# Performance work log

Measured on AMD Instinct MI355X. Metric: run time of the kernel, lower is better.

Reference implementation:

```python
import math
import jax, jax.numpy as jnp
from jax import lax

D_MODEL = 1024
BATCH = 4
SEQ = 8192
DEPTH = 4

MIX_WIDTH = 2 * D_MODEL
N_GROUPS = 4
GROUP_WIDTH = MIX_WIDTH // N_GROUPS
N_IN_SPLITS = 10
IN_WIDTH = N_IN_SPLITS * GROUP_WIDTH
EPS = 1e-6
S5_CH = 16
S5_GROUPS = GROUP_WIDTH // S5_CH
S5_STATE = 64
S5_DT_MIN = 1e-3
S5_DT_MAX = 1e-1
DA_HEADS = 4
DA_HEAD_DIM = GROUP_WIDTH // DA_HEADS // 2
DA_V_DIM = 2 * DA_HEAD_DIM
ROPE_THETA = 500000.0
ROPE_DIMS = DA_HEAD_DIM // 4
Q_BLOCK = 128
LRU_BLOCKS = 8
LRU_BLOCK_DIM = GROUP_WIDTH // LRU_BLOCKS
LRU_C = 8.0
CONV_WIDTH = 4
MEM_TOKENS = 256
MEM_HEADS = 4
MEM_HEAD_DIM = GROUP_WIDTH // MEM_HEADS


F32 = jnp.float32


def rms_norm(x, g):
    xf = x.astype(F32)
    y = xf * lax.rsqrt(jnp.mean(xf * xf, axis=-1, keepdims=True) + EPS)
    return (y * g.astype(F32)).astype(x.dtype)


def rope_partial(x, cos, sin):
    xf = x.astype(F32)
    half = ROPE_DIMS // 2
    x1, x2, xp = xf[..., :half], xf[..., half:ROPE_DIMS], xf[..., ROPE_DIMS:]
    out = jnp.concatenate([x1 * cos - x2 * sin, x2 * cos + x1 * sin, xp], axis=-1)
    return out.astype(x.dtype)


def s5_mixer(u, lam_re, lam_im, log_dt, b_re, b_im, c_re, c_im, d_skip, w_glu):
    B, L, _ = u.shape
    uf = u.astype(F32).reshape(B, L, S5_GROUPS, S5_CH)
    dt = jnp.exp(log_dt.astype(F32))[:, None]
    lr, li = lam_re.astype(F32), lam_im.astype(F32)
    mag = jnp.exp(lr * dt)
    abar_re = mag * jnp.cos(li * dt)
    abar_im = mag * jnp.sin(li * dt)
    den = lr * lr + li * li
    nr, ni = abar_re - 1.0, abar_im
    f_re = (nr * lr + ni * li) / den
    f_im = (ni * lr - nr * li) / den
    br, bi = b_re.astype(F32), b_im.astype(F32)
    bb_re = f_re[..., None] * br - f_im[..., None] * bi
    bb_im = f_re[..., None] * bi + f_im[..., None] * br
    bu_re = jnp.einsum('blgh,gph->blgp', uf, bb_re)
    bu_im = jnp.einsum('blgh,gph->blgp', uf, bb_im)
    a_re = jnp.broadcast_to(abar_re, bu_re.shape)
    a_im = jnp.broadcast_to(abar_im, bu_im.shape)

    def combine(e1, e2):
        a1r, a1i, b1r, b1i = e1
        a2r, a2i, b2r, b2i = e2
        return (a2r * a1r - a2i * a1i,
                a2r * a1i + a2i * a1r,
                a2r * b1r - a2i * b1i + b2r,
                a2r * b1i + a2i * b1r + b2i)

    _, _, xr, xi = lax.associative_scan(combine, (a_re, a_im, bu_re, bu_im), axis=1)
    y = (jnp.einsum('blgp,ghp->blgh', xr, c_re.astype(F32))
         - jnp.einsum('blgp,ghp->blgh', xi, c_im.astype(F32))
         + d_skip.astype(F32) * uf)
    y = jax.nn.gelu(y.reshape(B, L, GROUP_WIDTH)).astype(u.dtype)
    ga, gb = jnp.split(y @ w_glu, 2, axis=-1)
    return ga * jax.nn.sigmoid(gb)


def diff_attention(q, k, v, lam):
    B, L = q.shape[:2]
    nb = L // Q_BLOCK
    scale = DA_HEAD_DIM ** -0.5
    k1, k2 = k[..., 0, :], k[..., 1, :]
    qb = (q * scale).reshape(B, nb, Q_BLOCK, DA_HEADS, 2, DA_HEAD_DIM)
    qb = jnp.moveaxis(qb, 1, 0)
    kpos = jnp.arange(L)

    def block(args):
        qblk, i = args
        qpos = i * Q_BLOCK + jnp.arange(Q_BLOCK)
        mask = kpos[None, :] <= qpos[:, None]
        s1 = jnp.einsum('bqhd,bkhd->bhqk', qblk[..., 0, :], k1).astype(F32)
        s2 = jnp.einsum('bqhd,bkhd->bhqk', qblk[..., 1, :], k2).astype(F32)
        s1 = jnp.where(mask, s1, -1e30)
        s2 = jnp.where(mask, s2, -1e30)
        p = jax.nn.softmax(s1, axis=-1) - lam * jax.nn.softmax(s2, axis=-1)
        return jnp.einsum('bhqk,bkhd->bqhd', p.astype(v.dtype), v)

    out = lax.map(block, (qb, jnp.arange(nb)))
    return jnp.moveaxis(out, 0, 1).reshape(B, L, DA_HEADS, DA_V_DIM)


def rglru_mixer(x, conv_w, conv_b, w_a, b_a, w_x, b_x, lam):
    B, L, W = x.shape
    xc = lax.conv_general_dilated(
        x, conv_w[:, None, :], window_strides=(1,), padding=((CONV_WIDTH - 1, 0),),
        dimension_numbers=('NWC', 'WIO', 'NWC'), feature_group_count=W) + conv_b
    xf = xc.astype(F32)
    xb = xf.reshape(B, L, LRU_BLOCKS, LRU_BLOCK_DIM)
    r = jax.nn.sigmoid(jnp.einsum('blni,nij->blnj', xb, w_a.astype(F32)).reshape(B, L, W)
                       + b_a.astype(F32))
    i = jax.nn.sigmoid(jnp.einsum('blni,nij->blnj', xb, w_x.astype(F32)).reshape(B, L, W)
                       + b_x.astype(F32))
    log_a = -LRU_C * r * jax.nn.softplus(-lam.astype(F32))
    a = jnp.exp(log_a)
    mult = jnp.sqrt(-jnp.expm1(2.0 * log_a))
    b = mult * (i * xf)

    def combine(e1, e2):
        a1, b1 = e1
        a2, b2 = e2
        return a2 * a1, a2 * b1 + b2

    _, h = lax.associative_scan(combine, (a, b), axis=1)
    return h.astype(x.dtype)


def memory_attention(q, mem_n, w_mem_kv):
    B, L = q.shape[:2]
    k, v = jnp.split(mem_n @ w_mem_kv, 2, axis=-1)
    k = k.reshape(B, -1, MEM_HEADS, MEM_HEAD_DIM)
    v = v.reshape(B, -1, MEM_HEADS, MEM_HEAD_DIM)
    qh = q.reshape(B, L, MEM_HEADS, MEM_HEAD_DIM)
    s = jnp.einsum('blhd,bmhd->bhlm', qh, k).astype(F32) * (MEM_HEAD_DIM ** -0.5)
    p = jax.nn.softmax(s, axis=-1)
    return jnp.einsum('bhlm,bmhd->blhd', p.astype(v.dtype), v).reshape(B, L, GROUP_WIDTH)


def setup_inputs(seed: int = 0) -> dict:
    key = jax.random.key(seed)
    ks = jax.random.split(key, 32)

    def nrm(k, shape, scale):
        return jax.random.normal(k, shape, F32) * scale

    x = nrm(ks[0], (BATCH, SEQ, D_MODEL), 1.0)
    mem = nrm(ks[1], (BATCH, MEM_TOKENS, D_MODEL), 1.0)
    positions = jnp.broadcast_to(jnp.arange(SEQ, dtype=jnp.int32)[None, :], (BATCH, SEQ))
    norm_g = 1.0 + nrm(ks[2], (DEPTH, D_MODEL), 0.02)
    w_in = nrm(ks[3], (DEPTH, D_MODEL, IN_WIDTH), D_MODEL ** -0.5)
    w_out = nrm(ks[4], (DEPTH, MIX_WIDTH, D_MODEL), MIX_WIDTH ** -0.5)
    n = jnp.arange(S5_STATE, dtype=F32)
    s5_lambda_re = -0.5 + nrm(ks[5], (DEPTH, S5_GROUPS, S5_STATE), 0.01)
    s5_lambda_im = math.pi * n + nrm(ks[6], (DEPTH, S5_GROUPS, S5_STATE), 0.01)
    s5_log_dt = jax.random.uniform(ks[7], (DEPTH, S5_GROUPS), F32,
                                   math.log(S5_DT_MIN), math.log(S5_DT_MAX))
    bscale = (2.0 * S5_CH) ** -0.5
    cscale = (2.0 * S5_STATE) ** -0.5
    s5_b_re = nrm(ks[8], (DEPTH, S5_GROUPS, S5_STATE, S5_CH), bscale)
    s5_b_im = nrm(ks[9], (DEPTH, S5_GROUPS, S5_STATE, S5_CH), bscale)
    s5_c_re = nrm(ks[10], (DEPTH, S5_GROUPS, S5_CH, S5_STATE), cscale)
    s5_c_im = nrm(ks[11], (DEPTH, S5_GROUPS, S5_CH, S5_STATE), cscale)
    s5_d = nrm(ks[12], (DEPTH, S5_GROUPS, S5_CH), 1.0)
    s5_w_glu = nrm(ks[13], (DEPTH, GROUP_WIDTH, 2 * GROUP_WIDTH), GROUP_WIDTH ** -0.5)
    da_lambda_q1 = nrm(ks[14], (DEPTH, DA_HEAD_DIM), 0.1)
    da_lambda_k1 = nrm(ks[15], (DEPTH, DA_HEAD_DIM), 0.1)
    da_lambda_q2 = nrm(ks[16], (DEPTH, DA_HEAD_DIM), 0.1)
    da_lambda_k2 = nrm(ks[17], (DEPTH, DA_HEAD_DIM), 0.1)
    da_subln_g = 1.0 + nrm(ks[18], (DEPTH, DA_V_DIM), 0.02)
    lru_conv_w = nrm(ks[19], (DEPTH, CONV_WIDTH, GROUP_WIDTH), CONV_WIDTH ** -0.5)
    lru_conv_b = nrm(ks[20], (DEPTH, GROUP_WIDTH), 0.01)
    lru_w_a = nrm(ks[21], (DEPTH, LRU_BLOCKS, LRU_BLOCK_DIM, LRU_BLOCK_DIM), LRU_BLOCK_DIM ** -0.5)
    lru_b_a = nrm(ks[22], (DEPTH, GROUP_WIDTH), 0.01)
    lru_w_x = nrm(ks[23], (DEPTH, LRU_BLOCKS, LRU_BLOCK_DIM, LRU_BLOCK_DIM), LRU_BLOCK_DIM ** -0.5)
    lru_b_x = nrm(ks[24], (DEPTH, GROUP_WIDTH), 0.01)
    ua = jax.random.uniform(ks[25], (DEPTH, GROUP_WIDTH), F32, 0.9, 0.999)
    sa = ua ** (1.0 / LRU_C)
    lru_lambda = jnp.log(sa) - jnp.log1p(-sa)
    mem_norm_g = 1.0 + nrm(ks[26], (DEPTH, D_MODEL), 0.02)
    w_mem_kv = nrm(ks[27], (DEPTH, D_MODEL, 2 * GROUP_WIDTH), D_MODEL ** -0.5)
    final_norm_g = 1.0 + nrm(ks[28], (D_MODEL,), 0.02)
    return {"x": x, "mem": mem, "positions": positions, "norm_g": norm_g,
            "w_in": w_in, "w_out": w_out,
            "s5_lambda_re": s5_lambda_re, "s5_lambda_im": s5_lambda_im, "s5_log_dt": s5_log_dt,
            "s5_b_re": s5_b_re, "s5_b_im": s5_b_im, "s5_c_re": s5_c_re, "s5_c_im": s5_c_im,
            "s5_d": s5_d, "s5_w_glu": s5_w_glu,
            "da_lambda_q1": da_lambda_q1, "da_lambda_k1": da_lambda_k1,
            "da_lambda_q2": da_lambda_q2, "da_lambda_k2": da_lambda_k2, "da_subln_g": da_subln_g,
            "lru_conv_w": lru_conv_w, "lru_conv_b": lru_conv_b, "lru_w_a": lru_w_a,
            "lru_b_a": lru_b_a, "lru_w_x": lru_w_x, "lru_b_x": lru_b_x, "lru_lambda": lru_lambda,
            "mem_norm_g": mem_norm_g, "w_mem_kv": w_mem_kv, "final_norm_g": final_norm_g}


def reference(x, mem, positions, norm_g, w_in, w_out,
              s5_lambda_re, s5_lambda_im, s5_log_dt, s5_b_re, s5_b_im, s5_c_re, s5_c_im,
              s5_d, s5_w_glu,
              da_lambda_q1, da_lambda_k1, da_lambda_q2, da_lambda_k2, da_subln_g,
              lru_conv_w, lru_conv_b, lru_w_a, lru_b_a, lru_w_x, lru_b_x, lru_lambda,
              mem_norm_g, w_mem_kv, final_norm_g):
    B, L, _ = x.shape
    inv_freq = ROPE_THETA ** (-jnp.arange(0, ROPE_DIMS, 2, dtype=F32) / ROPE_DIMS)
    ang = positions.astype(F32)[..., None] * inv_freq
    cos = jnp.cos(ang)[:, :, None, None, :]
    sin = jnp.sin(ang)[:, :, None, None, :]

# ... rest of the reference not shown
```

## Files before the change

### kernel.hip

```cpp
#include <hip/hip_runtime.h>
#include <hip/hip_cooperative_groups.h>
#include <cstdio>
namespace cg = cooperative_groups;

typedef unsigned short bf16_t;
typedef __attribute__((ext_vector_type(8))) short bf16x8;
typedef __attribute__((ext_vector_type(4))) short s16x4;
typedef __attribute__((ext_vector_type(4))) float f32x4;

#define DI __device__ __forceinline__
#define MFMA16(a, b, c) __builtin_amdgcn_mfma_f32_16x16x32_bf16((a), (b), (c), 0, 0, 0)

constexpr int NT = 32768;
constexpr int SEQ = 8192;
constexpr int PW = 4608;
constexpr int C_AU = 0, C_AG = 512, C_Q = 1024, C_K = 1536, C_BG = 2048, C_CX = 2560, C_CG = 3072, C_MQ = 3584, C_MG = 4096;
constexpr int LDS_BYTES = 73728 + 64;

struct Params {
  const float *x, *mem; const int* pos;
  const float *norm_g, *w_in, *w_out, *s5_lre, *s5_lim, *s5_logdt, *s5_bre, *s5_bim, *s5_cre, *s5_cim, *s5_d, *s5_wglu;
  const float *da_q1, *da_k1, *da_q2, *da_k2, *da_g;
  const float *conv_w, *conv_b, *lru_wa, *lru_ba, *lru_wx, *lru_bx, *lru_lam, *memng, *w_memkv, *fng;
  float* out;
  bf16_t *proj, *vt, *xb, *wt_in, *wt_out, *wt_glu, *wt_mem, *memn, *memk, *memvt;
  float *rowss, *ropetab, *s5par, *s5st, *lrust, *lamv;
  bf16_t* s5bt;
  unsigned* ctr;
  unsigned* bar;
};

typedef __bf16 bf2_t __attribute__((ext_vector_type(2)));
typedef float f2_t __attribute__((ext_vector_type(2)));
DI unsigned pack2(float a, float b) { f2_t v = {a, b}; return __builtin_bit_cast(unsigned, __builtin_convertvector(v, bf2_t)); }
DI bf16_t f2bf(float x) { return (bf16_t)(pack2(x, 0.f) & 0xffffu); }
DI float bf2f(bf16_t h) { return __uint_as_float(((unsigned)h) << 16); }
DI float sigmoidf_(float x) { return 1.f / (1.f + __expf(-x)); }
DI float siluf_(float x) { return x / (1.f + __expf(-x)); }
DI int opaque_tid() { int t = threadIdx.x; asm volatile("" : "+v"(t)); return t; }
DI float quadmax(float x) {
  auto r = __builtin_amdgcn_permlane16_swap(__float_as_uint(x), __float_as_uint(x), false, false);
  const float m = fmaxf(__uint_as_float(r[0]), __uint_as_float(r[1]));
  auto q = __builtin_amdgcn_permlane32_swap(__float_as_uint(m), __float_as_uint(m), false, false);
  return fmaxf(__uint_as_float(q[0]), __uint_as_float(q[1]));
}
DI float quadsum(float x) {
  auto r = __builtin_amdgcn_permlane16_swap(__float_as_uint(x), __float_as_uint(x), false, false);
  const float m = __uint_as_float(r[0]) + __uint_as_float(r[1]);
  auto q = __builtin_amdgcn_permlane32_swap(__float_as_uint(m), __float_as_uint(m), false, false);
  return __uint_as_float(q[0]) + __uint_as_float(q[1]);
}
DI void wave_lds_sync() { asm volatile("s_waitcnt lgkmcnt(0)" ::: "memory"); __builtin_amdgcn_wave_barrier(); }
DI int swz(int row, int c) { return c ^ ((row >> 1) & 7); }

#define XB_TMO      128
#define XB_XCNT(j)  (256  + 64 * (j))
#define XB_XSUB(j)  (1280 + 64 * (j))
#define XB_XGEN(j)  (2304 + 64 * (j))
#define XB_TOP      3328
#define XB_TOPGEN   3392
#define XCD_BAR_WORDS 3456
#define XB_SPIN_CAP (1u << 18)
#define LAS __attribute__((address_space(3)))

__device__ __forceinline__ unsigned xb_ld(unsigned* p)              { return __hip_atomic_load(p, __ATOMIC_RELAXED, __HIP_MEMORY_SCOPE_AGENT); }
__device__ __forceinline__ unsigned xb_add(unsigned* p, unsigned v) { return __hip_atomic_fetch_add(p, v, __ATOMIC_RELAXED, __HIP_MEMORY_SCOPE_AGENT); }
__device__ __forceinline__ unsigned xb_xcc_id() { return (unsigned)__builtin_amdgcn_s_getreg((3 << 11) | 20) & 0xFu; }
#define XB_SPIN(cond, bar) do { unsigned _sp = 0; while (cond) { __builtin_amdgcn_s_sleep(1); \
    if ((++_sp & 255u) == 0u) { if (xb_ld(&(bar)[XB_TMO])) break; if (_sp > XB_SPIN_CAP) { atomicAdd(&(bar)[XB_TMO], 1u); break; } } } } while (0)

struct XcdBarrier {
    unsigned* bar; unsigned x;
    volatile LAS unsigned* st;
};

__device__ __forceinline__ XcdBarrier xcd_barrier_post(unsigned* bar, volatile LAS unsigned* st) {
    XcdBarrier b; b.bar = bar; b.x = xb_xcc_id(); b.st = st;
    if (threadIdx.x == 0) (void)xb_add(&bar[XB_XCNT(b.x)], 1u);
    return b;
}
__device__ __forceinline__ void xcd_barrier_complete(unsigned* bar, unsigned x, unsigned& nloc, unsigned& nx) {
    const unsigned G = gridDim.x * gridDim.y * gridDim.z;
    unsigned sum, cnt, mine, sp = 0u;
    for (;;) {
        sum = 0u; cnt = 0u; mine = 0u;
#pragma unroll
        for (unsigned j = 0; j < 16; ++j) { const unsigned c = xb_ld(&bar[XB_XCNT(j)]); sum += c; cnt += (c > 0u) ? 1u : 0u; mine = (j == x) ? c : mine; }
        if (sum == G) break;
        __builtin_amdgcn_s_sleep(1);
        if ((++sp & 255u) == 0u) { if (xb_ld(&bar[XB_TMO])) break; if (sp > XB_SPIN_CAP) { atomicAdd(&bar[XB_TMO], 1u); break; } }
    }
    nloc = mine > 0u ? mine : 1u; nx = cnt > 0u ? cnt : 1u;
}

__device__ __forceinline__ void xcd_barrier(const XcdBarrier& b) {
    asm volatile("s_waitcnt vmcnt(0)" ::: "memory");
    __syncthreads();
    if (threadIdx.x == 0) {
        unsigned* bar = b.bar;
        __builtin_amdgcn_s_waitcnt(0);
        unsigned nloc = b.st[0], nx = b.st[1];
        if (nloc == 0u) { xcd_barrier_complete(bar, b.x, nloc, nx); b.st[0] = nloc; b.st[1] = nx; }
        const unsigned old = xb_add(&bar[XB_XSUB(b.x)], 1u);
        const unsigned gen = old / nloc;
        if (old + 1u == (gen + 1u) * nloc) {
            __builtin_amdgcn_fence(__ATOMIC_RELEASE, "agent");
            asm volatile("s_waitcnt vmcnt(0)" ::: "memory");
            const unsigned og = xb_add(&bar[XB_TOP], 1u);
            const unsigned tg = og / nx;
            if (og + 1u == (tg + 1u) * nx) xb_add(&bar[XB_TOPGEN], 1u);
            else XB_SPIN(xb_ld(&bar[XB_TOPGEN]) == tg, bar);
            __builtin_amdgcn_fence(__ATOMIC_ACQUIRE, "agent");
            xb_add(&bar[XB_XGEN(b.x)], 1u);
            asm volatile("s_waitcnt vmcnt(0)" ::: "memory");
        } else {
            XB_SPIN(xb_ld(&bar[XB_XGEN(b.x)]) == gen, bar);
            __builtin_amdgcn_fence(__ATOMIC_ACQUIRE, "agent");
            asm volatile("s_waitcnt vmcnt(0)" ::: "memory");
        }
    }
    __syncthreads();
}


struct GemmArgs {
  const bf16_t* A; int lda; int mix;
  const bf16_t* Bt; int K;
};
DI int mixcol(int k0) { int g = k0 >> 9; int s = (g == 0) ? C_AG : (g == 1) ? C_BG : (g == 2) ? C_CG : C_MG; return s + (k0 & 511); }

enum { EPI_INPROJ = 0, EPI_MEMKV = 1, EPI_GLU = 2, EPI_OUT = 3 };

struct EpiArgs {
  const Params* p; int layer;
  const float* rowss;
// ... 84 lines not shown
        const int cc0 = (n0 & 511) + wn * 64 + nt * 16 + quad * 4;
        float v[4];
#pragma unroll
        for (int r = 0; r < 4; ++r) v[r] = acc[mt][nt][r] * rs;
        if (slot == 4) {
          const int b = row >> 13, l = row & 8191, h = cc0 >> 7, dv0 = cc0 & 127;
          const int lp = (l & ~31) | (((l >> 2) & 3) << 3) | (((l >> 4) & 1) << 2) | (l & 3);
#pragma unroll
          for (int r = 0; r < 4; ++r) p.vt[((size_t)((b * 4 + h) * 128 + dv0 + r)) * SEQ + lp] = f2bf(v[r]);
        } else {
          if (slot == 2 || slot == 3) {
            if (nt == 0) {
              const float* cs = p.ropetab + (size_t)row * 16 + (quad & 1) * 4;
              const float4 co = *(const float4*)cs, si = *(const float4*)(cs + 8);
              const float cov[4] = {co.x, co.y, co.z, co.w}, siv[4] = {si.x, si.y, si.z, si.w};
#pragma unroll
              for (int r = 0; r < 4; ++r) {
                const float pr = __shfl_xor(v[r], 32);
                v[r] = (quad < 2) ? (v[r] * cov[r] - pr * siv[r]) : (v[r] * cov[r] + pr * siv[r]);
              }
            }
            if (slot == 2) {
#pragma unroll
              for (int r = 0; r < 4; ++r) v[r] *= 0.18033688011112042f;
            }
          } else if (slot == 1 || slot == 5 || slot == 7 || slot == 9) {
#pragma unroll
            for (int r = 0; r < 4; ++r) v[r] = siluf_(v[r]);
          } else if (slot == 8) {
#pragma unroll
            for (int r = 0; r < 4; ++r) v[r] *= 0.12751743082459868f;
          }
          uint2 pk; pk.x = pack2(v[0], v[1]); pk.y = pack2(v[2], v[3]);
          *(uint2*)(p.proj + (size_t)row * PW + dbase + cc0) = pk;
        }
      }
    }
  } else if constexpr (EPI == EPI_MEMKV) {
    const int lm = ea.layer;
#pragma unroll
    for (int mt = 0; mt < 8; ++mt) {
      const int row = m0 + wm * 128 + mt * 16 + c16;
#pragma unroll
      for (int nt = 0; nt < 4; ++nt) {
        const int col0 = n0 + wn * 64 + nt * 16 + quad * 4;
        if (col0 < 512) {
          uint2 pk; pk.x = pack2(acc[mt][nt][0], acc[mt][nt][1]); pk.y = pack2(acc[mt][nt][2], acc[mt][nt][3]);
          *(uint2*)(p.memk + ((size_t)lm * 1024 + row) * 512 + col0) = pk;
        } else {
          const int cc0 = col0 - 512, h = cc0 >> 7, dv0 = cc0 & 127, b = row >> 8, m = row & 255;
          const int mp = (m & ~31) | (((m >> 2) & 3) << 3) | (((m >> 4) & 1) << 2) | (m & 3);
#pragma unroll
          for (int r = 0; r < 4; ++r) p.memvt[((size_t)((lm * 4 + b) * 4 + h) * 128 + dv0 + r) * 256 + mp] = f2bf(acc[mt][nt][r]);
        }
      }
    }
  } else if constexpr (EPI == EPI_GLU) {
    const int blk = (n0 + wn * 64) >> 6;
#pragma unroll
    for (int mt = 0; mt < 8; ++mt) {
      const int row = m0 + wm * 128 + mt * 16 + c16;
#pragma unroll
      for (int nt = 0; nt < 2; ++nt) {
        const int j0 = blk * 32 + nt * 16 + quad * 4;
        uint2* q = (uint2*)(p.proj + (size_t)row * PW + C_AG + j0);
        const uint2 gv = *q;
        const float g0 = __uint_as_float(gv.x << 16), g1 = __uint_as_float(gv.x & 0xffff0000u);
        const float g2 = __uint_as_float(gv.y << 16), g3 = __uint_as_float(gv.y & 0xffff0000u);
        uint2 o;
        o.x = pack2(acc[mt][nt][0] * sigmoidf_(acc[mt][nt + 2][0]) * g0, acc[mt][nt][1] * sigmoidf_(acc[mt][nt + 2][1]) * g1);
        o.y = pack2(acc[mt][nt][2] * sigmoidf_(acc[mt][nt + 2][2]) * g2, acc[mt][nt][3] * sigmoidf_(acc[mt][nt + 2][3]) * g3);
        *q = o;
      }
    }
  } else {
#pragma unroll
    for (int mt = 0; mt < 8; ++mt) {
      const int row = m0 + wm * 128 + mt * 16 + c16;
      float ss = 0.f;
#pragma unroll
      for (int nt = 0; nt < 4; ++nt) {
        const int col0 = n0 + wn * 64 + nt * 16 + quad * 4;
        const size_t idx = (size_t)row * 1024 + col0;
        const float4 xo = *(const float4*)(ea.xsrc + idx);
        float4 xn;
        xn.x = xo.x + acc[mt][nt][0]; xn.y = xo.y + acc[mt][nt][1]; xn.z = xo.z + acc[mt][nt][2]; xn.w = xo.w + acc[mt][nt][3];
        *(float4*)(p.out + idx) = xn;
        ss += xn.x * xn.x + xn.y * xn.y + xn.z * xn.z + xn.w * xn.w;
        if (ea.gnext) {
          const float4 g = *(const float4*)(ea.gnext + col0);
          uint2 o; o.x = pack2(xn.x * g.x, xn.y * g.y); o.y = pack2(xn.z * g.z, xn.w * g.w);
          *(uint2*)(p.xb + idx) = o;
        }
      }
      ss = quadsum(ss);
      if (quad == 0) atomicAdd(ea.rowss_next + row, ss);
    }
  }
}

template <int NS, int QT>
struct AttnState {
  f32x4 O[NS][8][QT];
  float l[NS][QT];
};

template <int NS, int QT>
DI void attn_core(AttnState<NS, QT>& st, const bf16_t* qp, int qstride, const bf16_t* kp, int kstride,
                          const bf16_t* vtp, int vtstride, int nkt, int qpos0, bool causal, char* lds) {
  const int tid = opaque_tid(), lane = tid & 63, w = tid >> 6, c16 = lane & 15, quad = lane >> 4;
  bf16x8 qf[QT][4];
#pragma unroll
  for (int qt = 0; qt < QT; ++qt)
#pragma unroll
    for (int f = 0; f < 4; ++f)
      qf[qt][f] = *(const bf16x8*)(qp + (size_t)(w * 16 * QT + qt * 16 + c16) * qstride + f * 32 + quad * 8);
  float m[NS][QT];
#pragma unroll
  for (int s = 0; s < NS; ++s)
#pragma unroll
    for (int qt = 0; qt < QT; ++qt) {
      m[s][qt] = 0.f; st.l[s][qt] = 0.f;
#pragma unroll
      for (int d = 0; d < 8; ++d) st.O[s][d][qt] = f32x4{0.f, 0.f, 0.f, 0.f};
    }
  const int prow = lane >> 3, pch = lane & 7;
  unsigned koff[4], voff[4];
#pragma unroll
  for (int i = 0; i < 4; ++i) {
    const int pi = w * 4 + i;
    { const int row = (pi & 7) * 8 + prow, sub = pi >> 3, c = pch ^ ((row >> 1) & 7);
      koff[i] = (unsigned)((row * kstride + sub * 64 + c * 8) * 2); }
    { const int row = pi * 8 + prow, c = pch ^ ((row >> 1) & 7);
      voff[i] = (unsigned)((row * vtstride + c * 8) * 2); }
  }
  auto gload = [&](int kt, int buf) {
    char* base = lds + buf * 32768;
    const char* kt_base = (const char*)(kp + (size_t)kt * 64 * kstride);
    const char* vt_base = (const char*)(vtp + (size_t)kt * 64);
#pragma unroll
    for (int i = 0; i < 4; ++i)
      __builtin_amdgcn_global_load_lds((const unsigned*)(kt_base + koff[i]), (unsigned*)(base + (w * 4 + i) * 1024 + lane * 16), 16, 0, 0);
#pragma unroll
    for (int i = 0; i < 4; ++i)
      __builtin_amdgcn_global_load_lds((const unsigned*)(vt_base + voff[i]), (unsigned*)(base + 16384 + (w * 4 + i) * 1024 + lane * 16), 16, 0, 0);
  };
  const int qw0 = qpos0 + w * 16 * QT;
  gload(0, 0); __syncthreads();
  for (int kt = 0; kt < nkt; ++kt) {
    if (kt + 1 < nkt) gload(kt + 1, (kt + 1) & 1);
    const char* Kb = lds + (kt & 1) * 32768;
    const char* Vb = Kb + 16384;
    const bool active = !causal || (kt * 64 <= qw0 + 16 * QT - 1);
    if (active) {
      const bool need_mask = causal && (kt * 64 + 63 > qw0);
      bf16x8 pf[NS][2][QT];
      f32x4 S[NS][4][QT];
#pragma unroll
      for (int s = 0; s < NS; ++s)
#pragma unroll
        for (int a = 0; a < 4; ++a)
#pragma unroll
          for (int qt = 0; qt < QT; ++qt) { const float nm = -m[s][qt]; S[s][a][qt] = f32x4{nm, nm, nm, nm}; }
      bf16x8 kfa[8], kfb[8], vfa[8], vfb[8];
#pragma unroll
      for (int i = 0; i < 8; ++i) {
        const int ksub = i & 3, row = ksub * 16 + c16, chunk = (i >> 2) * 4 + quad;
        kfa[i] = *(const bf16x8*)(Kb + row * 128 + (swz(row, chunk) << 4));
      }
      __builtin_amdgcn_sched_barrier(0);
#pragma unroll
      for (int i = 0; i < 8; ++i) {
        const int ksub = i & 3, row = ksub * 16 + c16, chunk = (i >> 2) * 4 + quad;
        kfb[i] = *(const bf16x8*)(Kb + 8192 + row * 128 + (swz(row, chunk) << 4));
      }
// ... 300 lines not shown
  const int qb = item >> 4, bh = item & 15, b = bh >> 2, h = bh & 3;
  const int tok0 = b * SEQ + qb * 64;
  const int tid_ = opaque_tid(), lane = tid_ & 63, w = tid_ >> 6, c16 = lane & 15, quad = lane >> 4;
  AttnState<1, 1> st;
  attn_core<1, 1>(st, p.proj + (size_t)tok0 * PW + C_MQ + h * 128, PW,
               p.memk + ((size_t)layer * 1024 + b * 256) * 512 + h * 128, 512,
               p.memvt + ((size_t)((layer * 4 + b) * 4 + h) * 128) * 256, 256, 4, 0, false, lds);
#pragma unroll
  for (int qt = 0; qt < 1; ++qt) {
    const float i1 = 1.f / st.l[0][qt];
    const int tok = tok0 + w * 16 + qt * 16 + c16;
#pragma unroll
    for (int d = 0; d < 8; ++d) {
      const int dv0 = d * 16 + quad * 4;
      bf16_t* g = p.proj + (size_t)tok * PW + C_MG + h * 128 + dv0;
      const uint2 gv = *(const uint2*)g;
      const float g0 = __uint_as_float(gv.x << 16), g1 = __uint_as_float(gv.x & 0xffff0000u);
      const float g2 = __uint_as_float(gv.y << 16), g3 = __uint_as_float(gv.y & 0xffff0000u);
      uint2 o;
      o.x = pack2(st.O[0][d][qt][0] * i1 * g0, st.O[0][d][qt][1] * i1 * g1);
      o.y = pack2(st.O[0][d][qt][2] * i1 * g2, st.O[0][d][qt][3] * i1 * g3);
      *(uint2*)g = o;
    }
  }
}

DI float gelu_tanh(float x) {
  const float u = 0.7978845608028654f * (x + 0.044715f * x * x * x);
  const float t = 1.f - 2.f / (1.f + __expf(2.f * u));
  return 0.5f * x * (1.f + t);
}

template <bool FINAL>
DI void s5_item(const Params& p, int layer, int item, char* lds) {
  const int gq = item & 7, c = (item >> 3) & 127, b = item >> 10;
  const int tid_ = opaque_tid(), lane = tid_ & 63, w = tid_ >> 6, c16 = lane & 15, quad = lane >> 4;
  const int g = gq * 4 + w;
  const int tok0 = b * SEQ + c * 64;
  float* bu = (float*)(lds + w * 16384);
  char* xsb = lds + w * 16384 + 8192;
  bf16x8 bbf[8];
  {
    const bf16_t* bt = p.s5bt + (size_t)(layer * 32 + g) * 128 * 32;
#pragma unroll
    for (int nt = 0; nt < 8; ++nt) bbf[nt] = *(const bf16x8*)(bt + (nt * 16 + c16) * 32 + quad * 8);
  }
  const float* par = p.s5par + (size_t)((layer * 32 + g) * 36) * 64 + lane;
  const float are = par[0], aim = par[64];
  float xr = 0.f, xi = 0.f;
  float* stp = p.s5st + ((size_t)((b * 32 + g) * 128)) * 128 + lane;
  bf16x8 cf[FINAL ? 4 : 1];
  float dsk = 0.f;
  if constexpr (FINAL) {
    xr = stp[c * 128]; xi = stp[c * 128 + 64];
    const float* cr = p.s5_cre + (size_t)((layer * 32 + g) * 16 + c16) * 64;
    const float* ci = p.s5_cim + (size_t)((layer * 32 + g) * 16 + c16) * 64;
#pragma unroll
    for (int ks = 0; ks < 4; ++ks) {
      const float* src = ((ks < 2) ? cr : ci) + (ks & 1) * 32 + quad * 8;
      const float sg = (ks < 2) ? 1.f : -1.f;
      const float4 v0 = *(const float4*)src, v1 = *(const float4*)(src + 4);
      union { unsigned u[4]; bf16x8 v; } pk;
      pk.u[0] = pack2(sg * v0.x, sg * v0.y); pk.u[1] = pack2(sg * v0.z, sg * v0.w);
      pk.u[2] = pack2(sg * v1.x, sg * v1.y); pk.u[3] = pack2(sg * v1.z, sg * v1.w);
      cf[ks] = pk.v;
    }
    dsk = p.s5_d[(layer * 32 + g) * 16 + c16];
  }
  for (int sc = 0; sc < 4; ++sc) {
    const int tb = tok0 + sc * 16;
    bf16x8 uf = bf16x8{0, 0, 0, 0, 0, 0, 0, 0};
    if (quad < 2) uf = *(const bf16x8*)(p.proj + (size_t)(tb + c16) * PW + C_AU + g * 16 + quad * 8);
    float uo[FINAL ? 4 : 1];
    if constexpr (FINAL) {
#pragma unroll
      for (int r = 0; r < 4; ++r) uo[r] = bf2f(p.proj[(size_t)(tb + quad * 4 + r) * PW + C_AU + g * 16 + c16]);
    }
#pragma unroll
    for (int nt = 0; nt < 8; ++nt) {
      f32x4 acc = MFMA16(uf, bbf[nt], (f32x4{0.f, 0.f, 0.f, 0.f}));
#pragma unroll
      for (int r = 0; r < 4; ++r) bu[(quad * 4 + r) * 128 + nt * 16 + c16] = acc[r];
    }
    wave_lds_sync();
#pragma unroll
    for (int tt = 0; tt < 16; ++tt) {
      const float br_ = bu[tt * 128 + lane], bi_ = bu[tt * 128 + 64 + lane];
      const float nr = are * xr - aim * xi + br_;
      const float ni = are * xi + aim * xr + bi_;
      xr = nr; xi = ni;
      if constexpr (FINAL) {
        *(bf16_t*)(xsb + tt * 256 + ((((lane >> 3)) ^ tt) << 4) + (lane & 7) * 2) = f2bf(xr);
        *(bf16_t*)(xsb + tt * 256 + (((8 + (lane >> 3)) ^ tt) << 4) + (lane & 7) * 2) = f2bf(xi);
      }
    }
    if constexpr (FINAL) {
      wave_lds_sync();
      f32x4 y = f32x4{0.f, 0.f, 0.f, 0.f};
#pragma unroll
      for (int ks = 0; ks < 4; ++ks) {
        const bf16x8 xf = *(const bf16x8*)(xsb + c16 * 256 + (((ks * 4 + quad) ^ c16) << 4));
        y = MFMA16(xf, cf[ks], y);
      }
#pragma unroll
      for (int r = 0; r < 4; ++r) {
        const float v = y[r] + dsk * uo[r];
        p.proj[(size_t)(tb + quad * 4 + r) * PW + C_AU + g * 16 + c16] = f2bf(gelu_tanh(v));
      }
    }
    wave_lds_sync();
  }
  if constexpr (!FINAL) { stp[c * 128] = xr; stp[c * 128 + 64] = xi; }
}

template <bool FINAL>
DI void lru_item(const Params& p, int layer, int item, char* lds) {
  const int half = item & 1, c = (item >> 1) & 127, b = item >> 8;
  const int tid_ = opaque_tid(), lane = tid_ & 63, w = tid_ >> 6, c16 = lane & 15, quad = lane >> 4;
  const int n = half * 4 + w, ch = n * 64 + lane;
  const int l0 = c * 64, tok0 = b * SEQ + l0;
  char* xcb = lds + w * 16384;
  float* aba = (float*)(xcb + 8192);
  float* abb = aba + 1024;
  bf16x8 wf[8][2];
  {
    const float* pa = p.lru_wa + (size_t)((layer * 8 + n) * 64) * 64;
    const float* px = p.lru_wx + (size_t)((layer * 8 + n) * 64) * 64;
#pragma unroll
    for (int nt = 0; nt < 8; ++nt) {
      const float* base = ((nt < 4) ? pa : px) + (nt & 3) * 16 + c16;
#pragma unroll
      for (int ks = 0; ks < 2; ++ks) {
        union { unsigned u[4]; bf16x8 v; } pk;
#pragma unroll
        for (int jj = 0; jj < 4; ++jj) {
          const int k = ks * 32 + quad * 8 + jj * 2;
          pk.u[jj] = pack2(base[k * 64], base[(k + 1) * 64]);
        }
        wf[nt][ks] = pk.v;
      }
    }
  }
  float bav[4], bxv[4], spv[4];
#pragma unroll
  for (int nt = 0; nt < 4; ++nt) {
    const int cch = layer * 512 + n * 64 + nt * 16 + c16;
    bav[nt] = p.lru_ba[cch]; bxv[nt] = p.lru_bx[cch];
    spv[nt] = 8.f * log1pf(expf(-p.lru_lam[cch])) * 1.4426950408889634f;
  }
  {
    const float cw0 = p.conv_w[(layer * 4 + 0) * 512 + ch], cw1 = p.conv_w[(layer * 4 + 1) * 512 + ch];
    const float cw2 = p.conv_w[(layer * 4 + 2) * 512 + ch], cw3 = p.conv_w[(layer * 4 + 3) * 512 + ch];
    const float cb = p.conv_b[layer * 512 + ch];
    const bf16_t* xp = p.proj + (size_t)tok0 * PW + C_CX + ch;
    bf16_t xin[67];
#pragma unroll
    for (int t = 0; t < 3; ++t) xin[t] = (l0 + t - 3 >= 0) ? xp[(t - 3) * PW] : (bf16_t)0;
#pragma unroll
    for (int t = 3; t < 67; ++t) xin[t] = xp[(size_t)(t - 3) * PW];
#pragma unroll
    for (int t = 0; t < 64; ++t) {
      const float xc = cw0 * bf2f(xin[t]) + cw1 * bf2f(xin[t + 1]) + cw2 * bf2f(xin[t + 2]) + cw3 * bf2f(xin[t + 3]) + cb;
      *(bf16_t*)(xcb + t * 128 + (swz(t, lane >> 3) << 4) + (lane & 7) * 2) = f2bf(xc);
    }
  }
  float hst = 0.f, pr = 1.f;
  float* stp = p.lrust + ((size_t)(b * 128) * 512 + ch) * 2;
  if constexpr (FINAL) hst = stp[(size_t)c * 1024 + 1];
  wave_lds_sync();
  for (int sc = 0; sc < 4; ++sc) {
    float gv[FINAL ? 16 : 1];
    if constexpr (FINAL) {
      const bf16_t* gp0 = p.proj + (size_t)(tok0 + sc * 16) * PW + C_CG + ch;
#pragma unroll
      for (int t = 0; t < 16; ++t) gv[t] = bf2f(gp0[(size_t)t * PW]);
    }
    f32x4 acc[8];
#pragma unroll
    for (int nt = 0; nt < 8; ++nt) acc[nt] = f32x4{0.f, 0.f, 0.f, 0.f};
    const int arow = sc * 16 + c16;
#pragma unroll
    for (int ks = 0; ks < 2; ++ks) {
      const bf16x8 af = *(const bf16x8*)(xcb + arow * 128 + (swz(arow, ks * 4 + quad) << 4));
#pragma unroll
      for (int nt = 0; nt < 8; ++nt) acc[nt] = MFMA16(af, wf[nt][ks], acc[nt]);
    }
#pragma unroll
    for (int nt = 0; nt < 4; ++nt) {
      const int chl = nt * 16 + c16;
#pragma unroll
      for (int r = 0; r < 4; ++r) {
        const int tl = sc * 16 + quad * 4 + r;
        const float xcv = bf2f(*(const bf16_t*)(xcb + tl * 128 + (swz(tl, chl >> 3) << 4) + (chl & 7) * 2));
        const float ga = acc[nt][r] + bav[nt], gx = acc[nt + 4][r] + bxv[nt];
        const float rr = __builtin_amdgcn_rcpf(1.f + __builtin_amdgcn_exp2f(-1.4426950408889634f * ga));
        const float ig = __builtin_amdgcn_rcpf(1.f + __builtin_amdgcn_exp2f(-1.4426950408889634f * gx));
        const float la2 = -spv[nt] * rr;
        const float a = __builtin_amdgcn_exp2f(la2);
        const float y = la2 * 1.3862943611198906f;
        float q = 1.f + y * (1.f / 6.f);
        q = 1.f + y * 0.2f * q; q = 1.f + y * 0.25f * q; q = 1.f + y * (1.f / 3.f) * q; q = 1.f + y * 0.5f * q;
        const float om = (y < -0.5f) ? (1.f - a * a) : (-y * q);
        const float mult = __builtin_amdgcn_sqrtf(om);
        aba[(quad * 4 + r) * 64 + chl] = a;
        abb[(quad * 4 + r) * 64 + chl] = mult * ig * xcv;
      }
    }
    wave_lds_sync();
#pragma unroll
    for (int tt = 0; tt < 16; ++tt) {
      const float a = aba[tt * 64 + lane], bv = abb[tt * 64 + lane];
      hst = a * hst + bv;
      if constexpr (FINAL) p.proj[(size_t)(tok0 + sc * 16 + tt) * PW + C_CG + ch] = f2bf(hst * gv[tt]);
      else pr *= a;
    }
    wave_lds_sync();
  }
  if constexpr (!FINAL) { *(float2*)(stp + (size_t)c * 1024) = make_float2(pr, hst); }
}

DI void transpose_tile(const Params& p, int t, char* lds) {
  const float* src; bf16_t* dst; int K, N, kt, nt, perm = 0;
  if (t < 5120) { int l = t / 1280, r = t % 1280; kt = r / 80; nt = r % 80; K = 1024; N = 5120; src = p.w_in + (size_t)l * K * N; dst = p.wt_in + (size_t)l * K * N; }
  else if (t < 7168) { t -= 5120; int l = t / 512, r = t % 512; kt = r / 16; nt = r % 16; K = 2048; N = 1024; src = p.w_out + (size_t)l * K * N; dst = p.wt_out + (size_t)l * K * N; }
  else if (t < 7680) { t -= 7168; int l = t / 128, r = t % 128; kt = r / 16; nt = r % 16; K = 512; N = 1024; src = p.s5_wglu + (size_t)l * K * N; dst = p.wt_glu + (size_t)l * K * N; perm = 1; }
  else { t -= 7680; int l = t / 256, r = t % 256; kt = r / 16; nt = r % 16; K = 1024; N = 1024; src = p.w_memkv + (size_t)l * K * N; dst = p.wt_mem + (size_t)l * K * N; }
  float* tile = (float*)lds;
  const int tid = opaque_tid(), ty = tid >> 4, tx = tid & 15;
  const int k0 = kt * 64, n0 = nt * 64;
#pragma unroll
  for (int i = 0; i < 4; ++i) {
    const int k = ty + 16 * i;
    const float4 v = *(const float4*)(src + (size_t)(k0 + k) * N + n0 + tx * 4);
    tile[k * 65 + tx * 4] = v.x; tile[k * 65 + tx * 4 + 1] = v.y; tile[k * 65 + tx * 4 + 2] = v.z; tile[k * 65 + tx * 4 + 3] = v.w;
  }
  __syncthreads();
  const int n = tid >> 2, kq = tid & 3;
  unsigned pk[8];
#pragma unroll
  for (int j = 0; j < 8; ++j) pk[j] = pack2(tile[(kq * 16 + 2 * j) * 65 + n], tile[(kq * 16 + 2 * j + 1) * 65 + n]);
  int row = n0 + n;
  if (perm) { const int j = row & 511; row = (j >> 5) * 64 + ((row >= 512) ? 32 : 0) + (j & 31); }
  uint4* d = (uint4*)(dst + (size_t)row * K + k0 + kq * 16);
  d[0] = make_uint4(pk[0], pk[1], pk[2], pk[3]);
  d[1] = make_uint4(pk[4], pk[5], pk[6], pk[7]);
  __syncthreads();
}

DI void phase0(const Params& p, char* lds) {
  const int tid = opaque_tid(), lane = tid & 63, w = tid >> 6;
  for (int t = blockIdx.x; t < 8704; t += gridDim.x) transpose_tile(p, t, lds);
  for (int it = blockIdx.x; it < 8192 + 1024; it += gridDim.x) {
    if (it < 8192) {
      const int row = it * 4 + w;
      const float* xr = p.x + (size_t)row * 1024;
      float4 v[4]; float ss = 0.f;
#pragma unroll
      for (int i = 0; i < 4; ++i) { v[i] = *(const float4*)(xr + i * 256 + lane * 4); ss += v[i].x * v[i].x + v[i].y * v[i].y + v[i].z * v[i].z + v[i].w * v[i].w; }
#pragma unroll
      for (int o = 32; o >= 1; o >>= 1) ss += __shfl_xor(ss, o);
#pragma unroll
      for (int i = 0; i < 4; ++i) {
        const int col = i * 256 + lane * 4;
        const float4 g = *(const float4*)(p.norm_g + col);
        uint2 o; o.x = pack2(v[i].x * g.x, v[i].y * g.y); o.y = pack2(v[i].z * g.z, v[i].w * g.w);
        *(uint2*)(p.xb + (size_t)row * 1024 + col) = o;
      }
      if (lane == 0) p.rowss[row] = ss;
    } else {
      const int r = (it - 8192) * 4 + w, l = r >> 10, mr = r & 1023;
      const float* xr = p.mem + (size_t)mr * 1024;
      float4 v[4]; float ss = 0.f;
#pragma unroll
      for (int i = 0; i < 4; ++i) { v[i] = *(const float4*)(xr + i * 256 + lane * 4); ss += v[i].x * v[i].x + v[i].y * v[i].y + v[i].z * v[i].z + v[i].w * v[i].w; }
#pragma unroll
      for (int o = 32; o >= 1; o >>= 1) ss += __shfl_xor(ss, o);
      const float rs = rsqrtf(ss * (1.f / 1024.f) + 1e-6f);
#pragma unroll
      for (int i = 0; i < 4; ++i) {
        const int col = i * 256 + lane * 4;
        const float4 g = *(const float4*)(p.memng + l * 1024 + col);
        uint2 o; o.x = pack2(v[i].x * rs * g.x, v[i].y * rs * g.y); o.y = pack2(v[i].z * rs * g.z, v[i].w * rs * g.w);
        *(uint2*)(p.memn + (size_t)r * 1024 + col) = o;
      }
    }
  }
  const int gtid = blockIdx.x * 256 + tid, gstride = gridDim.x * 256;
  for (int i = gtid; i < NT * 8; i += gstride) {
    const int tok = i >> 3, f = i & 7;
    const float inv = powf(500000.f, -(float)(2 * f) / 16.f);
    const float ang = (float)p.pos[tok] * inv;
    float s, c; sincosf(ang, &s, &c);
    p.ropetab[tok * 16 + f] = c; p.ropetab[tok * 16 + 8 + f] = s;
  }
  for (int i = gtid; i < 4 * 32 * 64; i += gstride) {
    const int pp = i & 63, lg = i >> 6;
    const float dt = expf(p.s5_logdt[lg]);
    const float lr = p.s5_lre[i], li = p.s5_lim[i];
    const float mag = expf(lr * dt);
    const float are = mag * cosf(li * dt), aim = mag * sinf(li * dt);
    const float den = lr * lr + li * li;
    const float nr = are - 1.f, ni = aim;
    const float fre = (nr * lr + ni * li) / den, fim = (ni * lr - nr * li) / den;
    float* o = p.s5par + (size_t)lg * 36 * 64 + pp;
    o[0] = are; o[64] = aim;
    bf16_t* btr = p.s5bt + ((size_t)lg * 128 + pp) * 32;
    bf16_t* bti = btr + 64 * 32;
    for (int h = 0; h < 16; ++h) {
      const float br = p.s5_bre[(size_t)i * 16 + h], bi = p.s5_bim[(size_t)i * 16 + h];
      o[(2 + h) * 64] = fre * br - fim * bi;
      o[(18 + h) * 64] = fre * bi + fim * br;
      btr[h] = f2bf(fre * br - fim * bi); bti[h] = f2bf(fre * bi + fim * br);
      btr[16 + h] = 0; bti[16 + h] = 0;
    }
    float tr = are, ti = aim;
    for (int q = 0; q < 6; ++q) { const float a = tr * tr - ti * ti, bq = 2.f * tr * ti; tr = a; ti = bq; }
    o[34 * 64] = tr; o[35 * 64] = ti;
  }
  for (int i = gtid; i < 4 * NT; i += gstride) p.rowss[NT + i] = 0.f;
  if (gtid < 64) p.ctr[gtid] = 0u;
  if (gtid < 4) {
    float s1 = 0.f, s2 = 0.f;
    for (int j = 0; j < 64; ++j) { s1 += p.da_q1[gtid * 64 + j] * p.da_k1[gtid * 64 + j]; s2 += p.da_q2[gtid * 64 + j] * p.da_k2[gtid * 64 + j]; }
    p.lamv[gtid] = expf(s1) - expf(s2) + (0.8f - 0.6f * expf(-0.3f * (float)gtid));
  }
}

DI void carry_phase(const Params& p, int layer) {
  for (int it = blockIdx.x; it < 40; it += gridDim.x) {
    if (it < 32) {
      const int idx = it * 256 + threadIdx.x, b = idx >> 11, g = (idx >> 6) & 31, pp = idx & 63;
      const float* par = p.s5par + (size_t)((layer * 32 + g) * 36) * 64 + pp;
      const float tre = par[34 * 64], tim = par[35 * 64];
      float* base = p.s5st + ((size_t)((b * 32 + g) * 128)) * 128 + pp;
      float xr = 0.f, xi = 0.f;
      for (int c0 = 0; c0 < 128; c0 += 16) {
        float er[16], ei[16];
#pragma unroll
        for (int j = 0; j < 16; ++j) { er[j] = base[(c0 + j) * 128]; ei[j] = base[(c0 + j) * 128 + 64]; }
#pragma unroll
        for (int j = 0; j < 16; ++j) {
          base[(c0 + j) * 128] = xr; base[(c0 + j) * 128 + 64] = xi;
          const float nr = tre * xr - tim * xi + er[j];
          const float ni = tre * xi + tim * xr + ei[j];
          xr = nr; xi = ni;
        }
      }
    } else {
// ... 17 lines not shown
DI bool tile_map(int i, int ncols, int& m, int& n) {
  if (gridDim.x == 512) {
    const int x = blockIdx.x & 7, j = blockIdx.x >> 3, ncg = ncols >> 3;
    m = 16 * x + 8 * (i / ncg) + (j >> 3);
    n = 8 * (i % ncg) + (j & 7);
    return i < 2 * ncg;
  }
  const int t = blockIdx.x + i * gridDim.x;
  m = t / ncols; n = t % ncols;
  return t < 128 * ncols;
}

DI int next_item(unsigned* ctr, int* sh) {
  __syncthreads();
  if (threadIdx.x == 0) *sh = (int)atomicAdd(ctr, 1u);
  __syncthreads();
  return *sh;
}

__global__ void __launch_bounds__(256, 2) hymba_forward(Params p) {
  extern __shared__ __attribute__((aligned(16))) char lds[];
  __shared__ uint4 xb_words;
  cg::grid_group grid = cg::this_grid();
  int* sh_item = (int*)(lds + 73728);
  if (threadIdx.x == 0) xb_words = make_uint4(0u, 0u, 0u, 0u);
  __syncthreads();
  XcdBarrier xb = xcd_barrier_post(p.bar, (volatile LAS unsigned*)&xb_words);
  phase0(p, lds);
  if (gridDim.x == 0x7fffffffu) grid.sync();
  xcd_barrier(xb);
  for (int layer = 0; layer < 4; ++layer) {
    {
      GemmArgs ga; ga.A = p.xb; ga.lda = 1024; ga.mix = 0; ga.Bt = p.wt_in + (size_t)layer * 5120 * 1024; ga.K = 1024;
      EpiArgs ea; ea.p = &p; ea.layer = layer; ea.rowss = p.rowss + (size_t)layer * NT; ea.xsrc = nullptr; ea.gnext = nullptr; ea.rowss_next = nullptr;
      for (int i = 0;; ++i) { int m, n; if (!tile_map(i, 40, m, n)) break; gemm_tile<EPI_INPROJ>(ga, ea, m * 256, n * 128, lds); }
      if (layer == 0) {
        for (int t = blockIdx.x; t < 128; t += gridDim.x) {
          const int lm = t >> 5, r = t & 31;
          GemmArgs gm; gm.A = p.memn + (size_t)lm * 1024 * 1024; gm.lda = 1024; gm.mix = 0; gm.Bt = p.wt_mem + (size_t)lm * 1024 * 1024; gm.K = 1024;
          EpiArgs em = ea; em.layer = lm;
          gemm_tile<EPI_MEMKV>(gm, em, (r >> 3) * 256, (r & 7) * 128, lds);
        }
      }
    }
    xcd_barrier(xb);
    {
      unsigned* ctr = p.ctr + layer * 2;
      for (;;) {
        const int it = next_item(ctr, sh_item);
        if (it >= 1024 + 4096) break;
        if (it < 1024) lru_item<false>(p, layer, it, lds);
        else s5_item<false>(p, layer, it - 1024, lds);
      }
    }
    xcd_barrier(xb);
    carry_phase(p, layer);
    xcd_barrier(xb);
    {
      unsigned* actr = p.ctr + 16 + layer * 8 + (blockIdx.x & 7);
      for (;;) {
        const int it = next_item(actr, sh_item);
        if (it >= 256) break;
        diff_attn_item(p, layer, 127 - (it >> 1), (blockIdx.x & 7) * 2 + (it & 1), lds);
      }
      unsigned* ctr = p.ctr + layer * 2 + 1;
      for (;;) {
        const int it = next_item(ctr, sh_item);
        if (it >= 1024 + 4096 + 2048) break;
        if (it < 1024) lru_item<true>(p, layer, it, lds);
        else if (it < 5120) s5_item<true>(p, layer, it - 1024, lds);
        else mem_attn_item(p, layer, it - 5120, lds);
      }
    }
    xcd_barrier(xb);
    {
      GemmArgs ga; ga.A = p.proj + C_AU; ga.lda = PW; ga.mix = 0; ga.Bt = p.wt_glu + (size_t)layer * 1024 * 512; ga.K = 512;
      EpiArgs ea; ea.p = &p; ea.layer = layer; ea.rowss = nullptr; ea.xsrc = nullptr; ea.gnext = nullptr; ea.rowss_next = nullptr;
      for (int i = 0;; ++i) { int m, n; if (!tile_map(i, 8, m, n)) break; gemm_tile<EPI_GLU>(ga, ea, m * 256, n * 128, lds); }
    }
    xcd_barrier(xb);
    {
      GemmArgs ga; ga.A = p.proj; ga.lda = PW; ga.mix = 1; ga.Bt = p.wt_out + (size_t)layer * 1024 * 2048; ga.K = 2048;
      EpiArgs ea; ea.p = &p; ea.layer = layer; ea.rowss = nullptr;
      ea.xsrc = (layer == 0) ? p.x : p.out;
      ea.gnext = (layer < 3) ? (p.norm_g + (layer + 1) * 1024) : nullptr;
      ea.rowss_next = p.rowss + (size_t)(layer + 1) * NT;
      for (int i = 0;; ++i) { int m, n; if (!tile_map(i, 8, m, n)) break; gemm_tile<EPI_OUT>(ga, ea, m * 256, n * 128, lds); }
    }
    xcd_barrier(xb);
  }
  {
    const float* rss = p.rowss + (size_t)4 * NT;
    const size_t n4 = (size_t)NT * 256;
    for (size_t i = (size_t)blockIdx.x * 256 + threadIdx.x; i < n4; i += (size_t)gridDim.x * 256) {
      const int row = (int)(i >> 8), c4 = (int)(i & 255) * 4;
      const float rs = rsqrtf(rss[row] * (1.f / 1024.f) + 1e-6f);
      float4 v = *(float4*)(p.out + i * 4);
      const float4 g = *(const float4*)(p.fng + c4);
      v.x *= rs * g.x; v.y *= rs * g.y; v.z *= rs * g.z; v.w *= rs * g.w;
      *(float4*)(p.out + i * 4) = v;
    }
  }
}

extern "C" void kernel_launch(void* const* d_in, const int* in_sizes, int n_in, void* d_out, int out_size, void* d_ws,
                              size_t ws_size, hipStream_t stream) {
  Params p{};
  p.x = (const float*)d_in[0]; p.mem = (const float*)d_in[1]; p.pos = (const int*)d_in[2];
  p.norm_g = (const float*)d_in[3]; p.w_in = (const float*)d_in[4]; p.w_out = (const float*)d_in[5];
  p.s5_lre = (const float*)d_in[6]; p.s5_lim = (const float*)d_in[7]; p.s5_logdt = (const float*)d_in[8];
  p.s5_bre = (const float*)d_in[9]; p.s5_bim = (const float*)d_in[10]; p.s5_cre = (const float*)d_in[11];
  p.s5_cim = (const float*)d_in[12]; p.s5_d = (const float*)d_in[13]; p.s5_wglu = (const float*)d_in[14];
  p.da_q1 = (const float*)d_in[15]; p.da_k1 = (const float*)d_in[16]; p.da_q2 = (const float*)d_in[17];
  p.da_k2 = (const float*)d_in[18]; p.da_g = (const float*)d_in[19];
  p.conv_w = (const float*)d_in[20]; p.conv_b = (const float*)d_in[21]; p.lru_wa = (const float*)d_in[22];
  p.lru_ba = (const float*)d_in[23]; p.lru_wx = (const float*)d_in[24]; p.lru_bx = (const float*)d_in[25];
  p.lru_lam = (const float*)d_in[26]; p.memng = (const float*)d_in[27]; p.w_memkv = (const float*)d_in[28];
  p.fng = (const float*)d_in[29];
  p.out = (float*)d_out;
  char* ws = (char*)d_ws; size_t off = 0;
  auto take = [&](size_t bytes) { char* r = ws + off; off += (bytes + 255) & ~(size_t)255; return r; };
  p.proj = (bf16_t*)take((size_t)NT * PW * 2);
  p.vt = (bf16_t*)take((size_t)NT * 512 * 2);
  p.xb = (bf16_t*)take((size_t)NT * 1024 * 2);
  p.wt_in = (bf16_t*)take((size_t)4 * 5120 * 1024 * 2);
  p.wt_out = (bf16_t*)take((size_t)4 * 1024 * 2048 * 2);
  p.wt_glu = (bf16_t*)take((size_t)4 * 1024 * 512 * 2);
  p.wt_mem = (bf16_t*)take((size_t)4 * 1024 * 1024 * 2);
  p.memn = (bf16_t*)take((size_t)4 * 1024 * 1024 * 2);
  p.memk = (bf16_t*)take((size_t)4 * 1024 * 512 * 2);
  p.memvt = (bf16_t*)take((size_t)4 * 1024 * 512 * 2);
  p.rowss = (float*)take((size_t)5 * NT * 4);
  p.ropetab = (float*)take((size_t)NT * 16 * 4);
  p.s5par = (float*)take((size_t)4 * 32 * 36 * 64 * 4);
  p.s5st = (float*)take((size_t)4 * 32 * 128 * 128 * 4);
  p.lrust = (float*)take((size_t)4 * 128 * 512 * 2 * 4);
  p.lamv = (float*)take(256);
  p.s5bt = (bf16_t*)take((size_t)4 * 32 * 128 * 32 * 2);
  p.ctr = (unsigned*)take(1024);
  p.bar = (unsigned*)take((size_t)XCD_BAR_WORDS * 4);
  if (off > ws_size) { fprintf(stderr, "workspace too small: need %zu have %zu\n", off, ws_size); return; }
  static int grid_blocks = 0;
  if (!grid_blocks) {
    int dev = 0, cus = 0, per_cu = 0;
    hipGetDevice(&dev);
    hipDeviceGetAttribute(&cus, hipDeviceAttributeMultiprocessorCount, dev);
    hipFuncSetAttribute((const void*)hymba_forward, hipFuncAttributeMaxDynamicSharedMemorySize, LDS_BYTES);
    hipOccupancyMaxActiveBlocksPerMultiprocessor(&per_cu, hymba_forward, 256, LDS_BYTES);
    if (per_cu < 1) per_cu = 1;
    if (per_cu > 2) per_cu = 2;
    grid_blocks = cus * per_cu;
  }
  hipMemsetAsync(p.bar, 0, (size_t)XCD_BAR_WORDS * 4, stream);
  void* args[] = {&p};
  hipError_t e = hipLaunchCooperativeKernel((const void*)hymba_forward, dim3(grid_blocks), dim3(256), args, LDS_BYTES, stream);
  if (e != hipSuccess) fprintf(stderr, "cooperative launch failed: %s (grid %d)\n", hipGetErrorString(e), grid_blocks);
}
```

Measured before the change: 6.570 ms.

## Keep residual stream in bf16 and fold RMSNorm gain into input weights

The inter-layer residual is now carried only as the bf16 buffer `xb`. The out-projection epilogue reads the previous residual from `xb` and writes back bf16, and fp32 `out` is written only in the last layer. This removes the fp32 read/write of the residual per layer. The per-layer norm gain is multiplied into `w_in` during the weight transpose, so the prologue and epilogue no longer apply it. The intra-wave LDS syncs in the S5 and LRU items become full block barriers. Accumulating the residual in bf16 across layers lowers numerical precision, and the extra block barriers may add stalls.

Result: no change. 6.441 ms (-2.0%).

```diff
diff --git a/kernel.hip b/kernel.hip
--- a/kernel.hip
+++ b/kernel.hip
@@ -50,7 +50,6 @@
   auto q = __builtin_amdgcn_permlane32_swap(__float_as_uint(m), __float_as_uint(m), false, false);
   return __uint_as_float(q[0]) + __uint_as_float(q[1]);
 }
-DI void wave_lds_sync() { asm volatile("s_waitcnt lgkmcnt(0)" ::: "memory"); __builtin_amdgcn_wave_barrier(); }
 DI int swz(int row, int c) { return c ^ ((row >> 1) & 7); }
 
 #define XB_TMO      128
@@ -301,15 +300,20 @@
       for (int nt = 0; nt < 4; ++nt) {
         const int col0 = n0 + wn * 64 + nt * 16 + quad * 4;
         const size_t idx = (size_t)row * 1024 + col0;
-        const float4 xo = *(const float4*)(ea.xsrc + idx);
+        float4 xo;
+        if (ea.xsrc) xo = *(const float4*)(ea.xsrc + idx);
+        else {
+          const uint2 u = *(const uint2*)(p.xb + idx);
+          xo = make_float4(__uint_as_float(u.x << 16), __uint_as_float(u.x & 0xffff0000u), __uint_as_float(u.y << 16), __uint_as_float(u.y & 0xffff0000u));
+        }
         float4 xn;
         xn.x = xo.x + acc[mt][nt][0]; xn.y = xo.y + acc[mt][nt][1]; xn.z = xo.z + acc[mt][nt][2]; xn.w = xo.w + acc[mt][nt][3];
-        *(float4*)(p.out + idx) = xn;
         ss += xn.x * xn.x + xn.y * xn.y + xn.z * xn.z + xn.w * xn.w;
         if (ea.gnext) {
-          const float4 g = *(const float4*)(ea.gnext + col0);
-          uint2 o; o.x = pack2(xn.x * g.x, xn.y * g.y); o.y = pack2(xn.z * g.z, xn.w * g.w);
+          uint2 o; o.x = pack2(xn.x, xn.y); o.y = pack2(xn.z, xn.w);
           *(uint2*)(p.xb + idx) = o;
+        } else {
+          *(float4*)(p.out + idx) = xn;
         }
       }
       ss = quadsum(ss);
@@ -776,7 +780,7 @@
 #pragma unroll
       for (int r = 0; r < 4; ++r) bu[(quad * 4 + r) * 128 + nt * 16 + c16] = acc[r];
     }
-    wave_lds_sync();
+    __syncthreads();
 #pragma unroll
     for (int tt = 0; tt < 16; ++tt) {
       const float br_ = bu[tt * 128 + lane], bi_ = bu[tt * 128 + 64 + lane];
@@ -789,7 +793,7 @@
       }
     }
     if constexpr (FINAL) {
-      wave_lds_sync();
+      __syncthreads();
       f32x4 y = f32x4{0.f, 0.f, 0.f, 0.f};
 #pragma unroll
       for (int ks = 0; ks < 4; ++ks) {
@@ -802,7 +806,7 @@
         p.proj[(size_t)(tb + quad * 4 + r) * PW + C_AU + g * 16 + c16] = f2bf(gelu_tanh(v));
       }
     }
-    wave_lds_sync();
+    __syncthreads();
   }
   if constexpr (!FINAL) { stp[c * 128] = xr; stp[c * 128 + 64] = xi; }
 }
@@ -861,7 +865,7 @@
   float hst = 0.f, pr = 1.f;
   float* stp = p.lrust + ((size_t)(b * 128) * 512 + ch) * 2;
   if constexpr (FINAL) hst = stp[(size_t)c * 1024 + 1];
-  wave_lds_sync();
+  __syncthreads();
   for (int sc = 0; sc < 4; ++sc) {
     float gv[FINAL ? 16 : 1];
     if constexpr (FINAL) {
@@ -900,7 +904,7 @@
         abb[(quad * 4 + r) * 64 + chl] = mult * ig * xcv;
       }
     }
-    wave_lds_sync();
+    __syncthreads();
 #pragma unroll
     for (int tt = 0; tt < 16; ++tt) {
       const float a = aba[tt * 64 + lane], bv = abb[tt * 64 + lane];
@@ -908,14 +912,15 @@
       if constexpr (FINAL) p.proj[(size_t)(tok0 + sc * 16 + tt) * PW + C_CG + ch] = f2bf(hst * gv[tt]);
       else pr *= a;
     }
-    wave_lds_sync();
+    __syncthreads();
   }
   if constexpr (!FINAL) { *(float2*)(stp + (size_t)c * 1024) = make_float2(pr, hst); }
 }
 
 DI void transpose_tile(const Params& p, int t, char* lds) {
   const float* src; bf16_t* dst; int K, N, kt, nt, perm = 0;
-  if (t < 5120) { int l = t / 1280, r = t % 1280; kt = r / 80; nt = r % 80; K = 1024; N = 5120; src = p.w_in + (size_t)l * K * N; dst = p.wt_in + (size_t)l * K * N; }
+  const float* gs = nullptr;
+  if (t < 5120) { int l = t / 1280, r = t % 1280; kt = r / 80; nt = r % 80; K = 1024; N = 5120; src = p.w_in + (size_t)l * K * N; dst = p.wt_in + (size_t)l * K * N; gs = p.norm_g + l * 1024; }
   else if (t < 7168) { t -= 5120; int l = t / 512, r = t % 512; kt = r / 16; nt = r % 16; K = 2048; N = 1024; src = p.w_out + (size_t)l * K * N; dst = p.wt_out + (size_t)l * K * N; }
   else if (t < 7680) { t -= 7168; int l = t / 128, r = t % 128; kt = r / 16; nt = r % 16; K = 512; N = 1024; src = p.s5_wglu + (size_t)l * K * N; dst = p.wt_glu + (size_t)l * K * N; perm = 1; }
   else { t -= 7680; int l = t / 256, r = t % 256; kt = r / 16; nt = r % 16; K = 1024; N = 1024; src = p.w_memkv + (size_t)l * K * N; dst = p.wt_mem + (size_t)l * K * N; }
@@ -932,7 +937,11 @@
   const int n = tid >> 2, kq = tid & 3;
   unsigned pk[8];
 #pragma unroll
-  for (int j = 0; j < 8; ++j) pk[j] = pack2(tile[(kq * 16 + 2 * j) * 65 + n], tile[(kq * 16 + 2 * j + 1) * 65 + n]);
+  for (int j = 0; j < 8; ++j) {
+    const int kk = kq * 16 + 2 * j;
+    const float s0 = gs ? gs[kt * 64 + kk] : 1.f, s1 = gs ? gs[kt * 64 + kk + 1] : 1.f;
+    pk[j] = pack2(tile[kk * 65 + n] * s0, tile[(kk + 1) * 65 + n] * s1);
+  }
   int row = n0 + n;
   if (perm) { const int j = row & 511; row = (j >> 5) * 64 + ((row >= 512) ? 32 : 0) + (j & 31); }
   uint4* d = (uint4*)(dst + (size_t)row * K + k0 + kq * 16);
@@ -956,8 +965,7 @@
 #pragma unroll
       for (int i = 0; i < 4; ++i) {
         const int col = i * 256 + lane * 4;
-        const float4 g = *(const float4*)(p.norm_g + col);
-        uint2 o; o.x = pack2(v[i].x * g.x, v[i].y * g.y); o.y = pack2(v[i].z * g.z, v[i].w * g.w);
+        uint2 o; o.x = pack2(v[i].x, v[i].y); o.y = pack2(v[i].z, v[i].w);
         *(uint2*)(p.xb + (size_t)row * 1024 + col) = o;
       }
       if (lane == 0) p.rowss[row] = ss;
@@ -1141,7 +1149,7 @@
     {
       GemmArgs ga; ga.A = p.proj; ga.lda = PW; ga.mix = 1; ga.Bt = p.wt_out + (size_t)layer * 1024 * 2048; ga.K = 2048;
       EpiArgs ea; ea.p = &p; ea.layer = layer; ea.rowss = nullptr;
-      ea.xsrc = (layer == 0) ? p.x : p.out;
+      ea.xsrc = (layer == 0) ? p.x : nullptr;
       ea.gnext = (layer < 3) ? (p.norm_g + (layer + 1) * 1024) : nullptr;
       ea.rowss_next = p.rowss + (size_t)(layer + 1) * NT;
       for (int i = 0;; ++i) { int m, n; if (!tile_map(i, 8, m, n)) break; gemm_tile<EPI_OUT>(ga, ea, m * 256, n * 128, lds); }
```
